# Kernel optimization log

Hardware: AMD Instinct MI355X
Metric: run time of the kernel (lower is better)

Reference implementation:

```python
"""Hybrid decoder layer: macaron SwiGLU pair around a parallel-head-group token mixer.

Each layer computes:
  x = x + 1/2 * SwiGLU(RMSNorm(x))                       (first half-step FFN)
  h = RMSNorm(x); p = h @ W_in                             (one combined input projection)
      p columns -> [q | k | v | o | i,f gates | pool channels]
      head group A (4 heads x 128): causal mLSTM matrix memory (chunkwise-parallel)
      head group B (4 channel groups x 128): causal multi-scale mean pooling minus self
  x = x + concat(A, B) @ W_out                              (one output projection)
  x = x + 1/2 * SwiGLU(RMSNorm(x))                       (second half-step FFN)
followed by a final RMSNorm.

Input  x: (BATCH, SEQ, D_MODEL) float32.
Output  : (BATCH, SEQ, D_MODEL).
"""
import jax, jax.numpy as jnp
from jax import lax

D_MODEL = 1024
BATCH = 1
SEQ = 16384
DEPTH = 1

D_MIX = D_MODEL
MLSTM_WIDTH = D_MIX // 2
N_MLSTM_HEADS = 4
HEAD_DIM = MLSTM_WIDTH // N_MLSTM_HEADS
POOL_WIDTH = D_MIX - MLSTM_WIDTH
POOL_WINDOWS = (2, 4, 8, 16)
N_POOL_GROUPS = len(POOL_WINDOWS)
POOL_GROUP_DIM = POOL_WIDTH // N_POOL_GROUPS
CONV_WIDTH = 4
CHUNK = 64
D_FF = 2816
EPS = 1e-6
OFF_QK = 0
OFF_V = 2 * MLSTM_WIDTH
OFF_O = 3 * MLSTM_WIDTH
OFF_G = 4 * MLSTM_WIDTH
OFF_P = OFF_G + 2 * N_MLSTM_HEADS
D_IN_PROJ = OFF_P + POOL_WIDTH


def rmsnorm(x, g):
    xf = x.astype(jnp.float32)
    y = xf * lax.rsqrt(jnp.mean(xf * xf, axis=-1, keepdims=True) + EPS)
    return (y * g.astype(jnp.float32)).astype(x.dtype)


def swiglu(h, w_gate, w_up, w_down):
    return (jax.nn.silu(h @ w_gate) * (h @ w_up)) @ w_down


def causal_dwconv(u, w, b):
    k_w, c = w.shape
    y = lax.conv_general_dilated(
        u, w[:, None, :].astype(u.dtype), window_strides=(1,),
        padding=[(k_w - 1, 0)], dimension_numbers=('NWC', 'WIO', 'NWC'),
        feature_group_count=c)
    return y + b.astype(u.dtype)


def mlstm_chunkwise(q, k, v, i_pre, f_pre):
    """Stabilised mLSTM, chunkwise-parallel.
    q, k, v: (B, S, H, d) float32; i_pre, f_pre: (B, S, H) float32.
    Returns (B, S, H*d)."""
    bsz, s, nh, d = q.shape
    nc = s // CHUNK
    to_chunks = lambda t: t.reshape(bsz, nc, CHUNK, nh, d).transpose(0, 3, 1, 2, 4)
    gate_chunks = lambda t: t.reshape(bsz, nc, CHUNK, nh).transpose(0, 3, 1, 2)
    qc = to_chunks(q)
    kc = to_chunks(k) * (d ** -0.5)
    vc = to_chunks(v)
    ig = gate_chunks(i_pre)
    bcum = jnp.cumsum(jax.nn.log_sigmoid(gate_chunks(f_pre)), axis=-1)

    def step(carry, inp):
        c_st, n_st, m_st = carry
        k_c, v_c, b_c, i_c = inp
        g = b_c[..., -1]
        a = g[..., None] - b_c + i_c
        m_new = jnp.maximum(g + m_st, jnp.max(a, axis=-1))
        w = jnp.exp(a - m_new[..., None])
        decay = jnp.exp(g + m_st - m_new)
        c_new = decay[..., None, None] * c_st + jnp.einsum('bhlk,bhlv->bhkv', k_c * w[..., None], v_c)
        n_new = decay[..., None] * n_st + jnp.einsum('bhl,bhlk->bhk', w, k_c)
        return (c_new, n_new, m_new), (c_st, n_st, m_st)

    init = (jnp.zeros((bsz, nh, d, d), jnp.float32),
            jnp.zeros((bsz, nh, d), jnp.float32),
            jnp.zeros((bsz, nh), jnp.float32))
    xs = (jnp.moveaxis(kc, 2, 0), jnp.moveaxis(vc, 2, 0),
          jnp.moveaxis(bcum, 2, 0), jnp.moveaxis(ig, 2, 0))
    _, (c_prev, n_prev, m_prev) = lax.scan(step, init, xs)
    c_prev = jnp.moveaxis(c_prev, 0, 2)
    n_prev = jnp.moveaxis(n_prev, 0, 2)
    m_prev = jnp.moveaxis(m_prev, 0, 2)

    causal = jnp.tril(jnp.ones((CHUNK, CHUNK), dtype=bool))
    inter_log = bcum + m_prev[..., None]
    dlog = bcum[..., :, None] - bcum[..., None, :] + ig[..., None, :]
    dlog = jnp.where(causal, dlog, -jnp.inf)
    m_t = jnp.maximum(inter_log, jnp.max(dlog, axis=-1))
    dw = jnp.exp(dlog - m_t[..., None])
    inter_w = jnp.exp(inter_log - m_t)
    scores = jnp.einsum('bhcld,bhcsd->bhcls', qc, kc) * dw
    num = (jnp.einsum('bhcls,bhcsd->bhcld', scores, vc)
           + inter_w[..., None] * jnp.einsum('bhcld,bhcdv->bhclv', qc, c_prev))
    qn = jnp.sum(scores, axis=-1) + inter_w * jnp.einsum('bhcld,bhcd->bhcl', qc, n_prev)
    den = jnp.maximum(jnp.abs(qn), jnp.exp(-m_t))
    h = num / den[..., None]
    return h.transpose(0, 2, 3, 1, 4).reshape(bsz, s, nh * d)


def multiscale_pool(u, pool_w, pool_scale):
    """u: (B, S, POOL_WIDTH). Causal trailing-window mean minus self per channel group,
    then per-group linear map and per-channel scale."""
    bsz, s, _ = u.shape
    pos = jnp.arange(1, s + 1, dtype=jnp.int32)
    outs = []
    for gi, win in enumerate(POOL_WINDOWS):
        ug = u[..., gi * POOL_GROUP_DIM:(gi + 1) * POOL_GROUP_DIM].astype(jnp.float32)
        cs = jnp.cumsum(ug, axis=1)
        lag = jnp.pad(cs, ((0, 0), (win, 0), (0, 0)))[:, :s]
        count = jnp.minimum(pos, win).astype(jnp.float32)
        outs.append((cs - lag) / count[None, :, None] - ug)
    pooled = jnp.stack(outs, axis=2)
    mixed = jnp.einsum('bsgc,gcd->bsgd', pooled, pool_w.astype(jnp.float32))
    return mixed.reshape(bsz, s, POOL_WIDTH) * pool_scale.astype(jnp.float32)


def setup_inputs(seed: int = 0) -> dict:
    key = jax.random.key(seed)
    ks = jax.random.split(key, 24)
    nrm = lambda k, shape, scale: jax.random.normal(k, shape, jnp.float32) * scale
    gain = lambda k, shape: 1.0 + 0.1 * jax.random.normal(k, shape, jnp.float32)
    col_scale = jnp.ones((D_IN_PROJ,), jnp.float32).at[OFF_G:OFF_P].set(0.1)
    w_in = nrm(ks[5], (DEPTH, D_MODEL, D_IN_PROJ), D_MODEL ** -0.5) * col_scale
    b_i = nrm(ks[6], (DEPTH, N_MLSTM_HEADS), 0.1)
    b_f = jnp.linspace(3.0, 6.0, N_MLSTM_HEADS, dtype=jnp.float32)[None, :] + nrm(ks[7], (DEPTH, N_MLSTM_HEADS), 0.1)
    return {
        "x": nrm(ks[0], (BATCH, SEQ, D_MODEL), 1.0),
        "ffn1_norm": gain(ks[1], (DEPTH, D_MODEL)),
        "ffn1_w_gate": nrm(ks[2], (DEPTH, D_MODEL, D_FF), D_MODEL ** -0.5),
        "ffn1_w_up": nrm(ks[3], (DEPTH, D_MODEL, D_FF), D_MODEL ** -0.5),
        "ffn1_w_down": nrm(ks[4], (DEPTH, D_FF, D_MODEL), D_FF ** -0.5),
        "mix_norm": gain(ks[8], (DEPTH, D_MODEL)),
        "w_in": w_in,
        "b_gates": jnp.concatenate([b_i, b_f], axis=-1),
        "conv_w": nrm(ks[9], (DEPTH, CONV_WIDTH, 2 * MLSTM_WIDTH), CONV_WIDTH ** -0.5),
        "conv_b": nrm(ks[10], (DEPTH, 2 * MLSTM_WIDTH), 0.01),
        "mh_norm": gain(ks[11], (DEPTH, MLSTM_WIDTH)),
        "pool_w": nrm(ks[12], (DEPTH, N_POOL_GROUPS, POOL_GROUP_DIM, POOL_GROUP_DIM), POOL_GROUP_DIM ** -0.5),
        "pool_scale": gain(ks[13], (DEPTH, POOL_WIDTH)),
        "w_out": nrm(ks[14], (DEPTH, D_MIX, D_MODEL), D_MIX ** -0.5),
        "ffn2_norm": gain(ks[15], (DEPTH, D_MODEL)),
        "ffn2_w_gate": nrm(ks[16], (DEPTH, D_MODEL, D_FF), D_MODEL ** -0.5),
        "ffn2_w_up": nrm(ks[17], (DEPTH, D_MODEL, D_FF), D_MODEL ** -0.5),
        "ffn2_w_down": nrm(ks[18], (DEPTH, D_FF, D_MODEL), D_FF ** -0.5),
        "final_norm": gain(ks[19], (D_MODEL,)),
    }


def reference(x, ffn1_norm, ffn1_w_gate, ffn1_w_up, ffn1_w_down, mix_norm, w_in, b_gates,
              conv_w, conv_b, mh_norm, pool_w, pool_scale, w_out, ffn2_norm, ffn2_w_gate,
              ffn2_w_up, ffn2_w_down, final_norm):
    bsz, s, _ = x.shape
    for l in range(DEPTH):
        x = x + 0.5 * swiglu(rmsnorm(x, ffn1_norm[l]), ffn1_w_gate[l], ffn1_w_up[l], ffn1_w_down[l])

        h = rmsnorm(x, mix_norm[l])
        proj = h @ w_in[l]
        qk = jax.nn.silu(causal_dwconv(proj[..., OFF_QK:OFF_V], conv_w[l], conv_b[l]))
        q = qk[..., :MLSTM_WIDTH].astype(jnp.float32).reshape(bsz, s, N_MLSTM_HEADS, HEAD_DIM)
        k = qk[..., MLSTM_WIDTH:].astype(jnp.float32).reshape(bsz, s, N_MLSTM_HEADS, HEAD_DIM)
        v = proj[..., OFF_V:OFF_O].astype(jnp.float32).reshape(bsz, s, N_MLSTM_HEADS, HEAD_DIM)
        o_gate = jax.nn.sigmoid(proj[..., OFF_O:OFF_G].astype(jnp.float32))
        gates = proj[..., OFF_G:OFF_P].astype(jnp.float32) + b_gates[l].astype(jnp.float32)
        i_pre = gates[..., :N_MLSTM_HEADS]
        f_pre = gates[..., N_MLSTM_HEADS:]

        hm = mlstm_chunkwise(q, k, v, i_pre, f_pre).reshape(bsz, s, N_MLSTM_HEADS, HEAD_DIM)
        hm = hm * lax.rsqrt(jnp.mean(hm * hm, axis=-1, keepdims=True) + EPS)
        hm = o_gate * (hm.reshape(bsz, s, MLSTM_WIDTH) * mh_norm[l].astype(jnp.float32))

        hp = multiscale_pool(proj[..., OFF_P:], pool_w[l], pool_scale[l])

        mix = jnp.concatenate([hm, hp], axis=-1).astype(x.dtype) @ w_out[l]
        x = x + mix

        x = x + 0.5 * swiglu(rmsnorm(x, ffn2_norm[l]), ffn2_w_gate[l], ffn2_w_up[l], ffn2_w_down[l])
    return rmsnorm(x, final_norm)
```

## Files before the change

### kernel.hip

```cpp
#include <hip/hip_runtime.h>
#include <hip/hip_cooperative_groups.h>
#include <cstdio>
#include <cstdint>
namespace cg = cooperative_groups;

#define LAS __attribute__((address_space(3)))
typedef unsigned short bf16;
typedef short bf16x8 __attribute__((ext_vector_type(8)));
typedef float f32x4 __attribute__((ext_vector_type(4)));
typedef unsigned u32x4 __attribute__((ext_vector_type(4)));
typedef unsigned u32x2 __attribute__((ext_vector_type(2)));

constexpr int S = 16384, DM = 1024, DFF = 2816, NPROJ = 2816  , DINP = 2568;
constexpr int NCH = 256, CL = 64, NH = 4, HD = 128;
constexpr float EPS = 1e-6f;

constexpr size_t MiB = 1u << 20;
constexpr size_t WS_SS0 = 0 * MiB, WS_SS1 = 1 * MiB, WS_SS2 = 2 * MiB, WS_SS3 = 3 * MiB;
constexpr size_t WS_GATES = 4 * MiB;
constexpr size_t WS_DN = 4 * MiB + 512 * 1024;
constexpr size_t WS_BAR = 5 * MiB + 512 * 1024;
constexpr size_t WS_PCNT = WS_BAR + 16384;
constexpr size_t WS_SC = 5 * MiB;
constexpr size_t WS_WGU1 = 6 * MiB;
// ... 459 lines not shown
        if (it < N_F) {
            const int wi = it, nblk = wi & 15, cgp = (wi >> 4) & 15, g = wi >> 8, n = nblk * 64 + lane, c0 = cgp * 8;
            float a[8];
#pragma unroll
            for (int e = 0; e < 8; ++e) a[e] = 0.f;
            const float* pw = p.poolw + (size_t)(g * 128 + c0) * 128; const float* ps = p.pools + g * 128; const float* wo = p.wout + (size_t)(512 + g * 128) * DM + n;
            for (int d0 = 0; d0 < 128; d0 += 32) {
                float wv[32];
#pragma unroll
                for (int dd = 0; dd < 32; ++dd) wv[dd] = wo[(size_t)(d0 + dd) * DM];
#pragma unroll
                for (int dd = 0; dd < 32; ++dd) { const float w = wv[dd] * ps[d0 + dd];
#pragma unroll
                    for (int e = 0; e < 8; ++e) a[e] += pw[e * 128 + d0 + dd] * w; }
            }
            u32x4 o; o.x = pk2(a[0], a[1]); o.y = pk2(a[2], a[3]); o.z = pk2(a[4], a[5]); o.w = pk2(a[6], a[7]);
            *(u32x4*)(WOUT + (size_t)n * DM + 512 + g * 128 + c0) = o;
            continue;
        }
        it -= N_F;
        {
            const int idx = it * 64 + lane, rr = idx >> 7, kc = (idx & 127) * 8;
            u32x4 o = (u32x4){0u, 0u, 0u, 0u};
            if (rr < 8) {
                float v[8];
#pragma unroll
                for (int e = 0; e < 8; ++e) v[e] = p.win[(size_t)(kc + e) * DINP + 2048 + rr] * p.nmix[kc + e];
                o.x = pk2(v[0], v[1]); o.y = pk2(v[2], v[3]); o.z = pk2(v[4], v[5]); o.w = pk2(v[6], v[7]);
            }
            *(u32x4*)(WIN + (size_t)(2560 + rr) * DM + kc) = o;
        }
    }
}
__device__ __forceinline__ void p0_prologue(const Params& p, LAS unsigned char* lds, int G) {
    const int tid = threadIdx.x, lane = tid & 63, wave = __builtin_amdgcn_readfirstlane(tid >> 6);
    LAS float* scr = (LAS float*)(lds + wave * 8448);
    const int gw = blockIdx.x * 8 + wave, NGW = G * 8;
    cvt_gu(p, 0, scr, lane, gw, NGW);
    bf16* XB = (bf16*)(p.ws + WS_XB); float* SS0 = (float*)(p.ws + WS_SS0);
    for (int m0 = gw * 4; m0 < S; m0 += NGW * 4) {
        f32x4 v[4][4];
#pragma unroll
        for (int rr = 0; rr < 4; ++rr) { const f32x4* xr = (const f32x4*)(p.x + (size_t)(m0 + rr) * DM) + lane;
#pragma unroll
            for (int j = 0; j < 4; ++j) v[rr][j] = __builtin_nontemporal_load(xr + 64 * j); }
#pragma unroll
        for (int rr = 0; rr < 4; ++rr) {
            float s = 0.f;
#pragma unroll
            for (int j = 0; j < 4; ++j) s += (v[rr][j][0] * v[rr][j][0] + v[rr][j][1] * v[rr][j][1]) + (v[rr][j][2] * v[rr][j][2] + v[rr][j][3] * v[rr][j][3]);
            s = wave_sum(s);
            u32x2* o8 = (u32x2*)(XB + (size_t)(m0 + rr) * DM) + lane;
#pragma unroll
            for (int j = 0; j < 4; ++j) { u32x2 w; w.x = pk2(v[rr][j][0], v[rr][j][1]); w.y = pk2(v[rr][j][2], v[rr][j][3]); o8[64 * j] = w; }
            if (lane < 16) SS0[(size_t)(m0 + rr) * 16 + lane] = lane == 0 ? s : 0.f;
        }
    }
}
__device__ __forceinline__ bool slack_rank(int nwg, int G, int& gw, int& NGW) {
    const int imax = (nwg - 1) / G, cb = nwg - imax * G;
    if ((int)blockIdx.x < cb || cb >= G) return false;
    gw = ((int)blockIdx.x - cb) * 8 + (int)__builtin_amdgcn_readfirstlane(threadIdx.x >> 6); NGW = (G - cb) * 8; return true;
}

constexpr int L_QS = 0, L_KS = 17408, L_VT = 34816, L_CT = 53248, L_PS = 88064, L_OS = 97280, L_SM = 114688;
constexpr int QP = 136, TP = 72;

__device__ __forceinline__ int tsw(int row, int col) { return row * TP + (col ^ (((row >> 3) & 7) << 3)); }
__device__ __forceinline__ void unpack8(const u32x4 v, float (&f)[8]) {
    f[0] = __uint_as_float(v.x << 16); f[1] = __uint_as_float(v.x & 0xffff0000u); f[2] = __uint_as_float(v.y << 16); f[3] = __uint_as_float(v.y & 0xffff0000u);
    f[4] = __uint_as_float(v.z << 16); f[5] = __uint_as_float(v.z & 0xffff0000u); f[6] = __uint_as_float(v.w << 16); f[7] = __uint_as_float(v.w & 0xffff0000u);
}
__device__ __forceinline__ void conv8(const bf16* proj, int t, int ch, const float* cw, const float* cb, float sc, float (&o)[8]) {
    { const f32x4 b0 = *(const f32x4*)(cb + ch), b1 = *(const f32x4*)(cb + ch + 4);
      o[0] = b0[0]; o[1] = b0[1]; o[2] = b0[2]; o[3] = b0[3]; o[4] = b1[0]; o[5] = b1[1]; o[6] = b1[2]; o[7] = b1[3]; }
#pragma unroll
    for (int w = 0; w < 4; ++w) {
        const int tr = t - 3 + w;
        if (tr >= 0) {
            const u32x4 raw = *(const u32x4*)(proj + (size_t)tr * NPROJ + ch); float xv[8]; unpack8(raw, xv);
            const f32x4 w0 = *(const f32x4*)(cw + w * 1024 + ch), w1 = *(const f32x4*)(cw + w * 1024 + ch + 4);
            o[0] += w0[0] * xv[0]; o[1] += w0[1] * xv[1]; o[2] += w0[2] * xv[2]; o[3] += w0[3] * xv[3];
            o[4] += w1[0] * xv[4]; o[5] += w1[1] * xv[5]; o[6] += w1[2] * xv[6]; o[7] += w1[3] * xv[7];
        }
    }
#pragma unroll
    for (int e = 0; e < 8; ++e) o[e] = o[e] * sc * __builtin_amdgcn_rcpf(1.0f + __expf(-o[e]));
}
__device__ __forceinline__ void conv4x8(const bf16* proj, int t, int ch, const float* cw, const float* cb, float sc, float (&o)[4][8]) {
    u32x4 raw[7];
#pragma unroll
    for (int i = 0; i < 7; ++i) { const int tr = t - 3 + i; raw[i] = tr >= 0 ? *(const u32x4*)(proj + (size_t)tr * NPROJ + ch) : (u32x4){0u, 0u, 0u, 0u}; }
    { const f32x4 b0 = *(const f32x4*)(cb + ch), b1 = *(const f32x4*)(cb + ch + 4);
#pragma unroll
      for (int j = 0; j < 4; ++j) { o[j][0] = b0[0]; o[j][1] = b0[1]; o[j][2] = b0[2]; o[j][3] = b0[3]; o[j][4] = b1[0]; o[j][5] = b1[1]; o[j][6] = b1[2]; o[j][7] = b1[3]; } }
#pragma unroll
    for (int w = 0; w < 4; ++w) {
        const f32x4 w0 = *(const f32x4*)(cw + w * 1024 + ch), w1 = *(const f32x4*)(cw + w * 1024 + ch + 4);
        const float wv[8] = {w0[0], w0[1], w0[2], w0[3], w1[0], w1[1], w1[2], w1[3]};
#pragma unroll
        for (int j = 0; j < 4; ++j) { float xv[8]; unpack8(raw[j + w], xv);
#pragma unroll
            for (int e = 0; e < 8; ++e) o[j][e] += wv[e] * xv[e]; }
    }
#pragma unroll
    for (int j = 0; j < 4; ++j)
#pragma unroll
        for (int e = 0; e < 8; ++e) o[j][e] = o[j][e] * sc * __builtin_amdgcn_rcpf(1.0f + __expf(-o[j][e]));
}
__device__ __forceinline__ u32x4 pack8(const float (&v)[8]) { u32x4 o; o.x = pk2(v[0], v[1]); o.y = pk2(v[2], v[3]); o.z = pk2(v[4], v[5]); o.w = pk2(v[6], v[7]); return o; }

__device__ __forceinline__ void m1_phase(const Params& p, unsigned char* ldsg, int G) {
    const int tid = threadIdx.x, lane = tid & 63, wave = __builtin_amdgcn_readfirstlane(tid >> 6), fr = lane & 15, fq = lane >> 4;
    const int half = wave >> 2, hw = wave & 3, htid = tid & 255;
    unsigned char* ws = p.ws;
    const bf16* PROJ = (const bf16*)(ws + WS_HB); const float* GATES = (const float*)(ws + WS_GATES);
    bf16* DCB = (bf16*)p.out; bf16* QKC = (bf16*)((unsigned char*)p.out + 32 * MiB); float* DN = (float*)(ws + WS_DN); float* GARR = (float*)(ws + WS_SC); float* AMAXARR = GARR + 1024;
    bf16* KT = (bf16*)(ldsg + half * 40960); bf16* VT = KT + 128 * TP; float* sW = (float*)(ldsg + half * 40960 + 36864);
    for (int r = blockIdx.x; r < NCH * NH / 2; r += G) {
        const int c = r >> 1, h = 2 * (r & 1) + half, u = c * 4 + h, t0 = c * CL;
        if (hw == 0) {
            const float ig = GATES[(size_t)(t0 + lane) * 8 + h], fp = GATES[(size_t)(t0 + lane) * 8 + 4 + h];
            const float b = wave_incl_sum(log_sigmoid_f(fp), lane);
            const float g = __shfl(b, 63);
            const float a = g - b + ig;
            const float amax = wave_max(a);
            sW[lane] = expf(a - amax);
            if (lane == 0) { GARR[h * NCH + c] = g; AMAXARR[h * NCH + c] = amax; }
        }
        const int rg = htid >> 4, cgp = htid & 15, l0 = 4 * rg;
        float kk[4][8];
        {
            float qv[4][8];
            conv4x8(PROJ, t0 + l0, h * HD + cgp * 8, p.convw, p.convb, 1.0f, qv);
#pragma unroll
            for (int j = 0; j < 4; ++j) *(u32x4*)(QKC + (size_t)(t0 + l0 + j) * DM + h * HD + cgp * 8) = pack8(qv[j]);
        }
        asm volatile("" ::: "memory");
        conv4x8(PROJ, t0 + l0, 512 + h * HD + cgp * 8, p.convw, p.convb, 0.08838834764831845f, kk);
#pragma unroll
        for (int j = 0; j < 4; ++j) *(u32x4*)(QKC + (size_t)(t0 + l0 + j) * DM + 512 + h * HD + cgp * 8) = pack8(kk[j]);
        {
            u32x4 rv[4];
#pragma unroll
            for (int j = 0; j < 4; ++j) rv[j] = *(const u32x4*)(PROJ + (size_t)(t0 + l0 + j) * NPROJ + 1024 + h * HD + cgp * 8);
#pragma unroll
            for (int e = 0; e < 8; ++e) {
                const unsigned sh = (e & 1) * 16;
                u32x2 o; o.x = ((rv[0][e >> 1] >> sh) & 0xffffu) | (((rv[1][e >> 1] >> sh) & 0xffffu) << 16); o.y = ((rv[2][e >> 1] >> sh) & 0xffffu) | (((rv[3][e >> 1] >> sh) & 0xffffu) << 16);
                *(u32x2*)(VT + tsw(cgp * 8 + e, l0)) = o;
            }
        }
        __syncthreads();
        {
            const f32x4 w4 = *(const f32x4*)(sW + l0);
#pragma unroll
            for (int e = 0; e < 8; ++e) { u32x2 o; o.x = pk2(kk[0][e] * w4[0], kk[1][e] * w4[1]); o.y = pk2(kk[2][e] * w4[2], kk[3][e] * w4[3]); *(u32x2*)(KT + tsw(cgp * 8 + e, l0)) = o; }
        }
        __syncthreads();
        {
            bf16x8 av[2][2];
#pragma unroll
            for (int mi = 0; mi < 2; ++mi)
#pragma unroll
                for (int ks = 0; ks < 2; ++ks) av[mi][ks] = *(const bf16x8*)(VT + tsw(16 * (2 * hw + mi) + fr, ks * 32 + fq * 8));
#pragma unroll
            for (int nt = 0; nt < 8; ++nt) {
                bf16x8 bk[2];
#pragma unroll
                for (int ks = 0; ks < 2; ++ks) bk[ks] = *(const bf16x8*)(KT + tsw(16 * nt + fr, ks * 32 + fq * 8));
#pragma unroll
                for (int mi = 0; mi < 2; ++mi) {
                    f32x4 acc = (f32x4){0.f, 0.f, 0.f, 0.f};
#pragma unroll
                    for (int ks = 0; ks < 2; ++ks) acc = __builtin_amdgcn_mfma_f32_16x16x32_bf16(bk[ks], av[mi][ks], acc, 0, 0, 0);
                    u32x2 o; o.x = pk2(acc[0], acc[1]); o.y = pk2(acc[2], acc[3]);
                    { const int vd = 16 * (2 * hw + mi) + fr; *(u32x2*)(DCB + ((size_t)((h * 64 + (vd >> 1)) * NCH + c) << 8) + (vd & 1) * 128 + 16 * nt + fq * 4) = o; }
                }
            }
            if (htid < 128) { float s = 0.f;
#pragma unroll 8
                for (int l = 0; l < 64; ++l) s += bf2f(KT[htid * TP + l]);
                DN[(size_t)(h * NCH + c) * 128 + htid] = s; }
        }
        __syncthreads();
    }
    bf16* MIX = (bf16*)(ws + WS_MIX);
    for (int rb = blockIdx.x; rb < S / 64; rb += G) {
        const int cg8 = tid & 63, rg = tid >> 6, ch0 = cg8 * 8, gi = ch0 >> 7, win = 2 << gi, tq = rb * 64 + rg * 8;
        const bf16* up = PROJ + 2048 + ch0;
        u32x4 slot[23];
#pragma unroll
        for (int s = 0; s < 23; ++s) { const int row = tq - 15 + s; slot[s] = (s + win >= 16 && row >= 0) ? *(const u32x4*)(up + (size_t)row * NPROJ) : (u32x4){0u, 0u, 0u, 0u}; }
        float sum[8];
#pragma unroll
        for (int e = 0; e < 8; ++e) sum[e] = 0.f;
#pragma unroll
        for (int s = 0; s < 15; ++s) { float xv[8]; unpack8(slot[s], xv); const bool in = (s + win > 15);
#pragma unroll
            for (int e = 0; e < 8; ++e) sum[e] += in ? xv[e] : 0.f; }
#pragma unroll
        for (int i = 0; i < 8; ++i) {
            float ut[8]; unpack8(slot[15 + i], ut);
#pragma unroll
            for (int e = 0; e < 8; ++e) sum[e] += ut[e];
            const int t = tq + i; const float inv = 1.0f / (float)((t + 1) < win ? (t + 1) : win);
            float o[8];
#pragma unroll
            for (int e = 0; e < 8; ++e) o[e] = sum[e] * inv - ut[e];
            *(u32x4*)(MIX + (size_t)t * DM + 512 + ch0) = pack8(o);
            if (i < 7) {
                u32x4 d;
#pragma unroll
                for (int q = 0; q < 4; ++q) d[q] = gi == 0 ? slot[14 + i][q] : gi == 1 ? slot[12 + i][q] : gi == 2 ? slot[8 + i][q] : slot[i][q];
                float dv[8]; unpack8(d, dv);
#pragma unroll
                for (int e = 0; e < 8; ++e) sum[e] -= dv[e];
            }
        }
    }
}

__device__ __forceinline__ void m2_phase(const Params& p, unsigned char* ldsg, int G) {
    const int tid = threadIdx.x, lane = tid & 63, wave = __builtin_amdgcn_readfirstlane(tid >> 6);
    unsigned char* ws = p.ws;
    bf16* DCB = (bf16*)p.out; float* DN = (float*)(ws + WS_DN); const float* GARR = (const float*)(ws + WS_SC); const float* AMAXARR = GARR + 1024; float* MPREV = (float*)(ws + WS_SC) + 2048;
    float* sA = (float*)ldsg; float* sB = sA + 256; float* sAseg = sA + 512; float* sTot = sA + 1024;
    for (int it = blockIdx.x; it < 256; it += G) {
        const int h = it >> 6, slice = it & 63, c0 = 32 * wave;
        u32x2 x[32];
        char* ub = (char*)DCB + (((size_t)((h * 64 + slice) * NCH + c0) << 8) * 2);
        const unsigned loff = (unsigned)lane * 8u;
#pragma unroll
        for (int i = 0; i < 32; ++i) x[i] = *(const u32x2*)(ub + (size_t)i * 512 + loff);
        if (wave == 0) {
            const f32x4 g4 = *(const f32x4*)(GARR + h * NCH + 4 * lane), a4 = *(const f32x4*)(AMAXARR + h * NCH + 4 * lane);
            const float tot = (g4[0] + g4[1]) + (g4[2] + g4[3]);
            const float inc = wave_incl_sum(tot, lane); const float pbase = inc - tot;
            float P[5]; P[0] = pbase; P[1] = P[0] + g4[0]; P[2] = P[1] + g4[1]; P[3] = P[2] + g4[2]; P[4] = P[3] + g4[3];
            float z[4];
#pragma unroll
            for (int i = 0; i < 4; ++i) z[i] = a4[i] - P[i + 1];
            const float zl = fmaxf(fmaxf(z[0], z[1]), fmaxf(z[2], z[3]));
            const float zi = wave_incl_max(zl, lane); float zprev = __shfl_up(zi, 1); if (lane == 0) zprev = 0.f; zprev = fmaxf(zprev, 0.f);
            float Z = zprev;
#pragma unroll
            for (int i = 0; i < 4; ++i) {
                const float m = P[i] + Z; const float Zn = fmaxf(Z, z[i]); const float mn = P[i + 1] + Zn;
                sA[4 * lane + i] = expf(g4[i] + m - mn); sB[4 * lane + i] = expf(a4[i] - mn);
                if (slice == 0) MPREV[h * NCH + 4 * lane + i] = m;
                Z = Zn;
            }
        }
        __syncthreads();
        {
            float l0 = 0.f, l1 = 0.f, l2 = 0.f, l3 = 0.f, ap = 1.f;
#pragma unroll
            for (int i = 0; i < 32; ++i) { const float a = sA[c0 + i], b = sB[c0 + i];
                l0 = a * l0 + b * __uint_as_float(x[i].x << 16); l1 = a * l1 + b * __uint_as_float(x[i].x & 0xffff0000u);
                l2 = a * l2 + b * __uint_as_float(x[i].y << 16); l3 = a * l3 + b * __uint_as_float(x[i].y & 0xffff0000u); ap *= a; }
            *(f32x4*)(sTot + wave * 256 + lane * 4) = (f32x4){l0, l1, l2, l3};
            if (lane == 0) sAseg[wave] = ap;
        }
        __syncthreads();
        {
            float l0 = 0.f, l1 = 0.f, l2 = 0.f, l3 = 0.f;
            for (int j = 0; j < wave; ++j) { const float a = sAseg[j]; const f32x4 tv = *(const f32x4*)(sTot + j * 256 + lane * 4);
                l0 = a * l0 + tv[0]; l1 = a * l1 + tv[1]; l2 = a * l2 + tv[2]; l3 = a * l3 + tv[3]; }
#pragma unroll
            for (int i = 0; i < 32; ++i) { const float a = sA[c0 + i], b = sB[c0 + i];
                u32x2 o; o.x = pk2(l0, l1); o.y = pk2(l2, l3); *(u32x2*)(ub + (size_t)i * 512 + loff) = o;
                l0 = a * l0 + b * __uint_as_float(x[i].x << 16); l1 = a * l1 + b * __uint_as_float(x[i].x & 0xffff0000u);
                l2 = a * l2 + b * __uint_as_float(x[i].y << 16); l3 = a * l3 + b * __uint_as_float(x[i].y & 0xffff0000u); }
        }
        if (slice == 0) {
            __syncthreads();
            typedef float f32x2 __attribute__((ext_vector_type(2)));
            char* nb = (char*)DN + ((size_t)(h * NCH + c0) * 128) * 4;
            f32x2 y[32];
#pragma unroll
            for (int i = 0; i < 32; ++i) y[i] = *(const f32x2*)(nb + (size_t)i * 512 + loff);
            f32x2 l = (f32x2){0.f, 0.f};
#pragma unroll
            for (int i = 0; i < 32; ++i) l = l * sA[c0 + i] + y[i] * sB[c0 + i];
            *(f32x2*)(sTot + wave * 256 + lane * 2) = l;
            __syncthreads();
            l = (f32x2){0.f, 0.f};
            for (int j = 0; j < wave; ++j) l = l * sAseg[j] + *(const f32x2*)(sTot + j * 256 + lane * 2);
#pragma unroll
            for (int i = 0; i < 32; ++i) { *(f32x2*)(nb + (size_t)i * 512 + loff) = l; l = l * sA[c0 + i] + y[i] * sB[c0 + i]; }
        }
        __syncthreads();
    }
}

__device__ __forceinline__ void m3_phase(const Params& p, unsigned char* ldsg, int G) {
    const int tid = threadIdx.x, lane = tid & 63, wave = __builtin_amdgcn_readfirstlane(tid >> 6), fr = lane & 15, fq = lane >> 4;
    unsigned char* ws = p.ws;
    const bf16* PROJ = (const bf16*)(ws + WS_HB); const float* GATES = (const float*)(ws + WS_GATES); const bf16* QKC = (const bf16*)((const unsigned char*)p.out + 32 * MiB);
    const bf16* CPB = (const bf16*)p.out; const float* DN = (const float*)(ws + WS_DN); const float* MPREV = (const float*)(ws + WS_SC) + 2048;
    bf16* MIX = (bf16*)(ws + WS_MIX);
    bf16* Qs = (bf16*)(ldsg + L_QS); bf16* Ks = (bf16*)(ldsg + L_KS); bf16* VT = (bf16*)(ldsg + L_VT); bf16* CTs = (bf16*)(ldsg + L_CT); bf16* Ps = (bf16*)(ldsg + L_PS); bf16* Os = (bf16*)(ldsg + L_OS);
    float* sU = (float*)(ldsg + L_SM); float* sM = sU + 64; float* sIW = sU + 128; float* sEMT = sU + 192; float* sRS = sU + 256; float* sQN = sU + 320; float* sHS = sU + 384; float* sN = sU + 448;
    for (int u = blockIdx.x; u < NCH * NH; u += G) {
        const int c = u >> 2, h = u & 3, t0 = c * CL;
        {
            const int r = tid >> 4, cgp = tid & 15;
            u32x4 gq[2], gk[2], gv[2], go[2], gc[4];
#pragma unroll
            for (int pass = 0; pass < 2; ++pass) { const size_t t = t0 + r + 32 * pass;
                gq[pass] = *(const u32x4*)(QKC + t * DM + h * HD + cgp * 8); gk[pass] = *(const u32x4*)(QKC + t * DM + 512 + h * HD + cgp * 8);
                gv[pass] = *(const u32x4*)(PROJ + t * NPROJ + 1024 + h * HD + cgp * 8); go[pass] = *(const u32x4*)(PROJ + t * NPROJ + 1536 + h * HD + cgp * 8); }
#pragma unroll
            for (int i = 0; i < 4; ++i) { const int idx = tid + 512 * i; gc[i] = *(const u32x4*)(CPB + ((size_t)((h * 64 + (idx >> 5)) * NCH + c) << 8) + (idx & 31) * 8); }
            if (wave == 0) {
                const float ig = GATES[(size_t)(t0 + lane) * 8 + h], fp = GATES[(size_t)(t0 + lane) * 8 + 4 + h];
                const float b = wave_incl_sum(log_sigmoid_f(fp), lane);
                const float uu = ig - b;
                const float U = wave_incl_max(uu, lane);
                const float mp = MPREV[h * NCH + c];
                const float M = fmaxf(mp, U);
                sU[lane] = uu; sM[lane] = M; sIW[lane] = expf(mp - M); sEMT[lane] = expf(-(b + M)); sRS[lane] = 0.f; sHS[lane] = 0.f;
            } else if (wave == 1) {
                sN[lane] = DN[(size_t)(h * NCH + c) * 128 + lane]; sN[lane + 64] = DN[(size_t)(h * NCH + c) * 128 + 64 + lane];
            }
#pragma unroll
            for (int pass = 0; pass < 2; ++pass) { const int l = r + 32 * pass;
                *(u32x4*)(Qs + l * QP + cgp * 8) = gq[pass]; *(u32x4*)(Ks + l * QP + cgp * 8) = gk[pass]; *(u32x4*)(Os + l * QP + cgp * 8) = go[pass];
#pragma unroll
                for (int e = 0; e < 8; ++e) VT[tsw(cgp * 8 + e, l)] = (bf16)(gv[pass][e >> 1] >> ((e & 1) * 16)); }
#pragma unroll
            for (int i = 0; i < 4; ++i) { const int idx = tid + 512 * i, vd = idx >> 4, kc = (idx & 15) * 8; *(u32x4*)(CTs + vd * QP + kc) = gc[i]; }
        }
        __syncthreads();
        {
            const int l = tid >> 3, part = tid & 7; float s = 0.f;
#pragma unroll
            for (int e = 0; e < 16; ++e) s += bf2f(Qs[l * QP + part * 16 + e]) * sN[part * 16 + e];
            s += __shfl_xor(s, 1); s += __shfl_xor(s, 2); s += __shfl_xor(s, 4);
            if (part == 0) sQN[l] = s;
        }
        const int lt = wave >> 1;
        {
            bf16x8 aq[4];
#pragma unroll
            for (int ks = 0; ks < 4; ++ks) aq[ks] = *(const bf16x8*)(Qs + (16 * lt + fr) * QP + ks * 32 + fq * 8);
            float rs[4] = {0.f, 0.f, 0.f, 0.f};
#pragma unroll
            for (int si = 0; si < 2; ++si) {
                const int st = 2 * (wave & 1) + si;
                f32x4 acc = (f32x4){0.f, 0.f, 0.f, 0.f};
#pragma unroll
                for (int ks = 0; ks < 4; ++ks) { const bf16x8 b = *(const bf16x8*)(Ks + (16 * st + fr) * QP + ks * 32 + fq * 8); acc = __builtin_amdgcn_mfma_f32_16x16x32_bf16(aq[ks], b, acc, 0, 0, 0); }
                const int s = 16 * st + fr; const float us = sU[s];
#pragma unroll
                for (int j = 0; j < 4; ++j) { const int l = 16 * lt + fq * 4 + j; const float val = (s <= l) ? acc[j] * expf(us - sM[l]) : 0.f; Ps[l * TP + s] = (bf16)f2bf(val); rs[j] += val; }
            }
#pragma unroll
            for (int j = 0; j < 4; ++j) { float v = rs[j]; v += __shfl_xor(v, 1); v += __shfl_xor(v, 2); v += __shfl_xor(v, 4); v += __shfl_xor(v, 8); if (fr == 0) atomicAdd(&sRS[16 * lt + fq * 4 + j], v); }
        }
        __syncthreads();
        {
            f32x4 a1[4], a2[4];
#pragma unroll
            for (int n = 0; n < 4; ++n) { a1[n] = (f32x4){0.f, 0.f, 0.f, 0.f}; a2[n] = (f32x4){0.f, 0.f, 0.f, 0.f}; }
#pragma unroll
            for (int ks = 0; ks < 2; ++ks) { const bf16x8 a = *(const bf16x8*)(Ps + (16 * lt + fr) * TP + ks * 32 + fq * 8);
#pragma unroll
                for (int n = 0; n < 4; ++n) { const int nt = 4 * (wave & 1) + n; const bf16x8 b = *(const bf16x8*)(VT + tsw(16 * nt + fr, ks * 32 + fq * 8)); a1[n] = __builtin_amdgcn_mfma_f32_16x16x32_bf16(a, b, a1[n], 0, 0, 0); } }
#pragma unroll
            for (int ks = 0; ks < 4; ++ks) { const bf16x8 a = *(const bf16x8*)(Qs + (16 * lt + fr) * QP + ks * 32 + fq * 8);
#pragma unroll
                for (int n = 0; n < 4; ++n) { const int nt = 4 * (wave & 1) + n; const bf16x8 b = *(const bf16x8*)(CTs + (16 * nt + fr) * QP + ks * 32 + fq * 8); a2[n] = __builtin_amdgcn_mfma_f32_16x16x32_bf16(a, b, a2[n], 0, 0, 0); } }
#pragma unroll
            for (int j = 0; j < 4; ++j) {
                const int l = 16 * lt + fq * 4 + j; const float iw = sIW[l]; const float qn = sRS[l] + iw * sQN[l];
                const float den = fmaxf(fabsf(qn), sEMT[l]); const float inv = 1.0f / den; float hs = 0.f;
#pragma unroll
                for (int n = 0; n < 4; ++n) { const float v = (a1[n][j] + iw * a2[n][j]) * inv; hs += v * v; Ks[l * QP + 16 * (4 * (wave & 1) + n) + fr] = (bf16)f2bf(v); }
                hs += __shfl_xor(hs, 1); hs += __shfl_xor(hs, 2); hs += __shfl_xor(hs, 4); hs += __shfl_xor(hs, 8);
                if (fr == 0) atomicAdd(&sHS[l], hs);
            }
        }
        __syncthreads();
        {
            const int r = tid >> 4, cgp = tid & 15;
            const f32x4 n0 = *(const f32x4*)(p.mhn + h * HD + cgp * 8), n1 = *(const f32x4*)(p.mhn + h * HD + cgp * 8 + 4);
            const float nn[8] = {n0[0], n0[1], n0[2], n0[3], n1[0], n1[1], n1[2], n1[3]};
#pragma unroll
            for (int pass = 0; pass < 2; ++pass) { const int l = r + 32 * pass; const float rinv = 1.0f / sqrtf(sHS[l] * (1.0f / 128.0f) + EPS);
                float hv[8], ov[8], o[8]; unpack8(*(const u32x4*)(Ks + l * QP + cgp * 8), hv); unpack8(*(const u32x4*)(Os + l * QP + cgp * 8), ov);
#pragma unroll
                for (int e = 0; e < 8; ++e) o[e] = hv[e] * rinv * nn[e] * __builtin_amdgcn_rcpf(1.0f + __expf(-ov[e]));
                *(u32x4*)(MIX + (size_t)(t0 + l) * DM + h * HD + cgp * 8) = pack8(o); }
        }
        __syncthreads();
    }
}

#define XB_TMO      128
#define XB_XCNT(j)  (256  + 64 * (j))
#define XB_XSUB(j)  (1280 + 64 * (j))
#define XB_XGEN(j)  (2304 + 64 * (j))
#define XB_TOP      3328
#define XB_TOPGEN   3392
#define XCD_BAR_WORDS 3456
#define XB_SPIN_CAP (1u << 18)
__device__ __forceinline__ unsigned xb_ld(unsigned* p)              { return __hip_atomic_load(p, __ATOMIC_RELAXED, __HIP_MEMORY_SCOPE_AGENT); }
__device__ __forceinline__ unsigned xb_add(unsigned* p, unsigned v) { return __hip_atomic_fetch_add(p, v, __ATOMIC_RELAXED, __HIP_MEMORY_SCOPE_AGENT); }
__device__ __forceinline__ unsigned xb_xcc_id() { return (unsigned)__builtin_amdgcn_s_getreg((3 << 11) | 20) & 0xFu; }
#define XB_SPIN(cond, bar) do { unsigned _sp = 0; while (cond) { __builtin_amdgcn_s_sleep(1); \
    if ((++_sp & 255u) == 0u) { if (xb_ld(&(bar)[XB_TMO])) break; if (_sp > XB_SPIN_CAP) { atomicAdd(&(bar)[XB_TMO], 1u); break; } } } } while (0)
struct XcdBarrier { unsigned* bar; unsigned x; volatile LAS unsigned* st; };
__device__ __forceinline__ XcdBarrier xcd_barrier_post(unsigned* bar, volatile LAS unsigned* st) {
    XcdBarrier b; b.bar = bar; b.x = xb_xcc_id(); b.st = st;
    if (threadIdx.x == 0) (void)xb_add(&bar[XB_XCNT(b.x)], 1u);
    return b;
}
__device__ __forceinline__ void xcd_barrier_complete(unsigned* bar, unsigned x, unsigned& nloc, unsigned& nx) {
    const unsigned G = gridDim.x * gridDim.y * gridDim.z;
    unsigned sum, cnt, mine, sp = 0u;
    for (;;) {
        sum = 0u; cnt = 0u; mine = 0u;
#pragma unroll
        for (unsigned j = 0; j < 16; ++j) { const unsigned c = xb_ld(&bar[XB_XCNT(j)]); sum += c; cnt += (c > 0u) ? 1u : 0u; mine = (j == x) ? c : mine; }
        if (sum == G) break;
        __builtin_amdgcn_s_sleep(1);
        if ((++sp & 255u) == 0u) { if (xb_ld(&bar[XB_TMO])) break; if (sp > XB_SPIN_CAP) { atomicAdd(&bar[XB_TMO], 1u); break; } }
    }
    nloc = mine > 0u ? mine : 1u; nx = cnt > 0u ? cnt : 1u;
}
__device__ __forceinline__ void xcd_barrier(const XcdBarrier& b) {
    asm volatile("s_waitcnt vmcnt(0)" ::: "memory");
    __syncthreads();
    if (threadIdx.x == 0) {
        unsigned* bar = b.bar;
        __builtin_amdgcn_s_waitcnt(0);
        unsigned nloc = b.st[0], nx = b.st[1];
        if (nloc == 0u) { xcd_barrier_complete(bar, b.x, nloc, nx); b.st[0] = nloc; b.st[1] = nx; }
        const unsigned old = xb_add(&bar[XB_XSUB(b.x)], 1u);
        const unsigned gen = old / nloc;
        if (old + 1u == (gen + 1u) * nloc) {
            __builtin_amdgcn_fence(__ATOMIC_RELEASE, "agent");
            asm volatile("s_waitcnt vmcnt(0)" ::: "memory");
            const unsigned og = xb_add(&bar[XB_TOP], 1u);
            const unsigned tg = og / nx;
            if (og + 1u == (tg + 1u) * nx) xb_add(&bar[XB_TOPGEN], 1u);
            else XB_SPIN(xb_ld(&bar[XB_TOPGEN]) == tg, bar);
            __builtin_amdgcn_fence(__ATOMIC_ACQUIRE, "agent");
            xb_add(&bar[XB_XGEN(b.x)], 1u);
            asm volatile("s_waitcnt vmcnt(0)" ::: "memory");
        } else {
            XB_SPIN(xb_ld(&bar[XB_XGEN(b.x)]) == gen, bar);
            __builtin_amdgcn_fence(__ATOMIC_ACQUIRE, "agent");
            asm volatile("s_waitcnt vmcnt(0)" ::: "memory");
        }
    }
    __syncthreads();
}

__device__ __forceinline__ int fill_rtab(const pg8::StaticOrder& so, const float* ss, LAS float* rtab) {
    pg8::Unit u0; int pm0 = -1;
    if (so.next(0, u0)) { pm0 = u0.pm; if (threadIdx.x < 256) rtab[threadIdx.x] = pg8::row_rstd(ss, pm0 * 256 + (int)threadIdx.x); }
    __syncthreads();
    return pm0;
}
__global__ void __launch_bounds__(512, 2) fwd_megakernel(Params p) {
    extern __shared__ __attribute__((aligned(16))) unsigned char lds[];
    cg::grid_group grid = cg::this_grid();
    LAS unsigned char* ldsl = (LAS unsigned char*)lds;
    const int G = gridDim.x;
    unsigned char* ws = p.ws;
    bf16* XB = (bf16*)(ws + WS_XB); bf16* HB = (bf16*)(ws + WS_HB); bf16* MIX = (bf16*)(ws + WS_MIX);
    float* SS0 = (float*)(ws + WS_SS0); float* SS1 = (float*)(ws + WS_SS1); float* SS2 = (float*)(ws + WS_SS2); float* SS3 = (float*)(ws + WS_SS3);

    unsigned* barw = (unsigned*)(ws + WS_BAR);
    LAS float* rtab = (LAS float*)(ldsl + LDS_RTAB);
    volatile LAS unsigned* bst = (volatile LAS unsigned*)(ldsl + 131072);
    if (threadIdx.x < 2) bst[threadIdx.x] = 0u;
    if (p.ws == nullptr) grid.sync();
    {
        unsigned* flag = barw + 16384 - 64;
        constexpr unsigned MAGIC = 0x600DF1A6u;
        if (blockIdx.x == 0) {
            for (int i = threadIdx.x; i < 16384 - 64; i += 512) barw[i] = 0u;
            __threadfence(); __syncthreads();
            if (threadIdx.x == 0) { asm volatile("s_waitcnt vmcnt(0)" ::: "memory"); __hip_atomic_store(flag, MAGIC, __ATOMIC_RELEASE, __HIP_MEMORY_SCOPE_AGENT); }
        } else if (threadIdx.x == 0) {
            unsigned sp = 0; while (__hip_atomic_load(flag, __ATOMIC_RELAXED, __HIP_MEMORY_SCOPE_AGENT) != MAGIC) { __builtin_amdgcn_s_sleep(1); if (++sp > (1u << 22)) break; }
            __builtin_amdgcn_fence(__ATOMIC_ACQUIRE, "agent");
        }
        __syncthreads();
    }
    const XcdBarrier xb = xcd_barrier_post(barw, bst);
#define GSYNC() xcd_barrier(xb)
    p0_prologue(p, ldsl, G);
    GSYNC();
    if (blockIdx.x == 0 && threadIdx.x == 0) __hip_atomic_store(barw + 16384 - 64, 0u, __ATOMIC_RELAXED, __HIP_MEMORY_SCOPE_AGENT);
    { pg8::Gemm g{XB, (const bf16*)(ws + WS_WGU1), S, 2 * DFF, DM}; pg8::StaticOrder so; so.init(S, 2 * DFF, G, (int)blockIdx.x);
      const int pm0 = fill_rtab(so, SS0, rtab); pg8::EpiSwiGLU E{HB, DFF, SS0, rtab, pm0}; pg8::gemm_phase<pg8::EpiSwiGLU, pg8::StaticOrder, true, true>(ldsl, g, so, E); }
    { int sgw, sng; if (slack_rank((S / 256) * (2 * DFF / 256), G, sgw, sng)) { LAS float* scr = (LAS float*)(ldsl + (threadIdx.x >> 6) * 8448); const int lane = threadIdx.x & 63;
        slack1_items(p, scr, lane, sgw, sng); } }
    GSYNC();
    { pg8::Gemm g{HB, (const bf16*)(ws + WS_WD1), S, DM, DFF}; pg8::StaticOrder so; so.init(S, DM, G, (int)blockIdx.x);
      pg8::EpiResid<true> E{nullptr, XB, SS1, 0.5f}; pg8::gemm_phase<pg8::EpiResid<true>, pg8::StaticOrder, true, true>(ldsl, g, so, E); }
    GSYNC();
    { pg8::Gemm g{XB, (const bf16*)(ws + WS_WIN), S, NPROJ, DM}; pg8::StaticOrder so; so.init(S, NPROJ, G, (int)blockIdx.x);
      const int pm0 = fill_rtab(so, SS1, rtab); pg8::EpiProj E{HB, NPROJ, SS1, (float*)(ws + WS_GATES), p.bg, 10, rtab, pm0}; pg8::gemm_phase<pg8::EpiProj, pg8::StaticOrder, true, true>(ldsl, g, so, E); }
    { int sgw, sng; if (slack_rank((S / 256) * (NPROJ / 256), G, sgw, sng)) { LAS float* scr = (LAS float*)(ldsl + (threadIdx.x >> 6) * 8448); cvt_gu(p, 1, scr, threadIdx.x & 63, sgw, sng); } }
    GSYNC();
    m1_phase(p, lds, G);
    GSYNC();
    m2_phase(p, lds, G);
    GSYNC();
    m3_phase(p, lds, G);
    GSYNC();
    { pg8::Gemm g{MIX, (const bf16*)(ws + WS_WOUT), S, DM, DM}; pg8::StaticOrder so; so.init(S, DM, G, (int)blockIdx.x);
      pg8::EpiResid<true> E{nullptr, XB, SS2, 1.0f}; pg8::gemm_phase<pg8::EpiResid<true>, pg8::StaticOrder, true, true>(ldsl, g, so, E); }
    GSYNC();
    { pg8::Gemm g{XB, (const bf16*)(ws + WS_WGU2), S, 2 * DFF, DM}; pg8::StaticOrder so; so.init(S, 2 * DFF, G, (int)blockIdx.x);
      const int pm0 = fill_rtab(so, SS2, rtab); pg8::EpiSwiGLU E{HB, DFF, SS2, rtab, pm0}; pg8::gemm_phase<pg8::EpiSwiGLU, pg8::StaticOrder, true, true>(ldsl, g, so, E); }
    { int sgw, sng; if (slack_rank((S / 256) * (2 * DFF / 256), G, sgw, sng)) cvt_down(p, 1, (LAS float*)(ldsl + (threadIdx.x >> 6) * 8448), threadIdx.x & 63, sgw, sng); }
    GSYNC();
    { pg8::Gemm g{HB, (const bf16*)(ws + WS_WD2), S, DM, DFF}; pg8::StaticOrder so; so.init(S, DM, G, (int)blockIdx.x);
      pg8::EpiFinal E{XB, p.out, SS3, (unsigned*)(ws + WS_PCNT), p.nf, 0.5f}; pg8::gemm_phase<pg8::EpiFinal, pg8::StaticOrder, true, true>(ldsl, g, so, E); }
}

extern "C" void kernel_launch(void* const* d_in, const int* in_sizes, int n_in, void* d_out, int out_size, void* d_ws, size_t ws_size, hipStream_t stream) {
    static int grid_blocks = 0;
    if (grid_blocks == 0) {
        if (n_in != 19 || out_size != S * DM || ws_size < WS_END) { fprintf(stderr, "kernel_launch: unexpected problem (n_in %d, out %d, ws %zu)\n", n_in, out_size, ws_size); grid_blocks = -1; return; }
        int dev = 0, cus = 0, per_cu = 0;
        (void)hipGetDevice(&dev);
        (void)hipDeviceGetAttribute(&cus, hipDeviceAttributeMultiprocessorCount, dev);
        if (hipFuncSetAttribute((const void*)fwd_megakernel, hipFuncAttributeMaxDynamicSharedMemorySize, LDS_BYTES) != hipSuccess) { fprintf(stderr, "kernel_launch: hipFuncSetAttribute failed\n"); grid_blocks = -1; return; }
        if (hipOccupancyMaxActiveBlocksPerMultiprocessor(&per_cu, (const void*)fwd_megakernel, 512, LDS_BYTES) != hipSuccess || per_cu < 1) { fprintf(stderr, "kernel_launch: occupancy query gave %d\n", per_cu); per_cu = 1; }
        (void)hipGetLastError();
        grid_blocks = cus * 1;
        if (grid_blocks <= 0) grid_blocks = 256;
    }
    if (grid_blocks < 0) return;
    Params p{};
    p.x = (const float*)d_in[0]; p.n1 = (const float*)d_in[1]; p.wg1 = (const float*)d_in[2]; p.wu1 = (const float*)d_in[3]; p.wd1 = (const float*)d_in[4];
    p.nmix = (const float*)d_in[5]; p.win = (const float*)d_in[6]; p.bg = (const float*)d_in[7]; p.convw = (const float*)d_in[8]; p.convb = (const float*)d_in[9]; p.mhn = (const float*)d_in[10];
    p.poolw = (const float*)d_in[11]; p.pools = (const float*)d_in[12]; p.wout = (const float*)d_in[13]; p.n2 = (const float*)d_in[14]; p.wg2 = (const float*)d_in[15]; p.wu2 = (const float*)d_in[16]; p.wd2 = (const float*)d_in[17]; p.nf = (const float*)d_in[18];
    p.out = (float*)d_out; p.ws = (unsigned char*)d_ws;
    void* args[] = {&p};
    hipError_t e = hipLaunchCooperativeKernel((const void*)fwd_megakernel, dim3(grid_blocks), dim3(512), args, LDS_BYTES, stream);
    if (e != hipSuccess) fprintf(stderr, "cooperative launch failed: %s (grid %d)\n", hipGetErrorString(e), grid_blocks);
}
```

Before: 768.4 us.

## Prefetch next mLSTM chunk's global loads across iterations and use LDS-only barriers

The mLSTM intra-chunk phase now issues the global loads for the next (chunk, head) work unit into registers right after staging the current one into LDS. This lets memory latency overlap with the current unit's MFMA work. The __syncthreads calls become a barrier that waits only on LDS counters (lgkmcnt), so the outstanding prefetch loads do not stall the barriers. It also vectorises the q·n dot product and swaps exact exp, divide and sqrt for fast intrinsics, which costs more registers and gives slightly less accurate math.

Result: no change. 762.9 us (-0.7%).

```diff
diff --git a/kernel.hip b/kernel.hip
--- a/kernel.hip
+++ b/kernel.hip
@@ -785,27 +785,29 @@
     bf16* MIX = (bf16*)(ws + WS_MIX);
     bf16* Qs = (bf16*)(ldsg + L_QS); bf16* Ks = (bf16*)(ldsg + L_KS); bf16* VT = (bf16*)(ldsg + L_VT); bf16* CTs = (bf16*)(ldsg + L_CT); bf16* Ps = (bf16*)(ldsg + L_PS); bf16* Os = (bf16*)(ldsg + L_OS);
     float* sU = (float*)(ldsg + L_SM); float* sM = sU + 64; float* sIW = sU + 128; float* sEMT = sU + 192; float* sRS = sU + 256; float* sQN = sU + 320; float* sHS = sU + 384; float* sN = sU + 448;
+#define LBAR() do { asm volatile("s_waitcnt lgkmcnt(0)" ::: "memory"); __builtin_amdgcn_s_barrier(); asm volatile("" ::: "memory"); } while (0)
+    u32x4 gq[2], gk[2], gv[2], go[2], gc[4]; float g_ig = 0.f, g_fp = 0.f, g_mp = 0.f, g_n0 = 0.f, g_n1 = 0.f;
+#define M3_ISSUE(uu) do { const int c_ = (uu) >> 2, h_ = (uu) & 3, t0_ = c_ * CL, r_ = tid >> 4, cgp_ = tid & 15; \
+        _Pragma("unroll") for (int pass = 0; pass < 2; ++pass) { const size_t t = t0_ + r_ + 32 * pass; \
+            gq[pass] = *(const u32x4*)(QKC + t * DM + h_ * HD + cgp_ * 8); gk[pass] = *(const u32x4*)(QKC + t * DM + 512 + h_ * HD + cgp_ * 8); \
+            gv[pass] = *(const u32x4*)(PROJ + t * NPROJ + 1024 + h_ * HD + cgp_ * 8); go[pass] = *(const u32x4*)(PROJ + t * NPROJ + 1536 + h_ * HD + cgp_ * 8); } \
+        _Pragma("unroll") for (int i = 0; i < 4; ++i) { const int idx = tid + 512 * i; gc[i] = *(const u32x4*)(CPB + ((size_t)((h_ * 64 + (idx >> 5)) * NCH + c_) << 8) + (idx & 31) * 8); } \
+        g_ig = GATES[(size_t)(t0_ + lane) * 8 + h_]; g_fp = GATES[(size_t)(t0_ + lane) * 8 + 4 + h_]; g_mp = MPREV[h_ * NCH + c_]; \
+        g_n0 = DN[(size_t)(h_ * NCH + c_) * 128 + lane]; g_n1 = DN[(size_t)(h_ * NCH + c_) * 128 + 64 + lane]; } while (0)
+    if ((int)blockIdx.x < NCH * NH) M3_ISSUE((int)blockIdx.x);
     for (int u = blockIdx.x; u < NCH * NH; u += G) {
         const int c = u >> 2, h = u & 3, t0 = c * CL;
         {
             const int r = tid >> 4, cgp = tid & 15;
-            u32x4 gq[2], gk[2], gv[2], go[2], gc[4];
-#pragma unroll
-            for (int pass = 0; pass < 2; ++pass) { const size_t t = t0 + r + 32 * pass;
-                gq[pass] = *(const u32x4*)(QKC + t * DM + h * HD + cgp * 8); gk[pass] = *(const u32x4*)(QKC + t * DM + 512 + h * HD + cgp * 8);
-                gv[pass] = *(const u32x4*)(PROJ + t * NPROJ + 1024 + h * HD + cgp * 8); go[pass] = *(const u32x4*)(PROJ + t * NPROJ + 1536 + h * HD + cgp * 8); }
-#pragma unroll
-            for (int i = 0; i < 4; ++i) { const int idx = tid + 512 * i; gc[i] = *(const u32x4*)(CPB + ((size_t)((h * 64 + (idx >> 5)) * NCH + c) << 8) + (idx & 31) * 8); }
             if (wave == 0) {
-                const float ig = GATES[(size_t)(t0 + lane) * 8 + h], fp = GATES[(size_t)(t0 + lane) * 8 + 4 + h];
-                const float b = wave_incl_sum(log_sigmoid_f(fp), lane);
-                const float uu = ig - b;
+                const float b = wave_incl_sum(log_sigmoid_f(g_fp), lane);
+                const float uu = g_ig - b;
                 const float U = wave_incl_max(uu, lane);
-                const float mp = MPREV[h * NCH + c];
+                const float mp = g_mp;
                 const float M = fmaxf(mp, U);
                 sU[lane] = uu; sM[lane] = M; sIW[lane] = expf(mp - M); sEMT[lane] = expf(-(b + M)); sRS[lane] = 0.f; sHS[lane] = 0.f;
             } else if (wave == 1) {
-                sN[lane] = DN[(size_t)(h * NCH + c) * 128 + lane]; sN[lane + 64] = DN[(size_t)(h * NCH + c) * 128 + 64 + lane];
+                sN[lane] = g_n0; sN[lane + 64] = g_n1;
             }
 #pragma unroll
             for (int pass = 0; pass < 2; ++pass) { const int l = r + 32 * pass;
@@ -814,12 +816,15 @@
                 for (int e = 0; e < 8; ++e) VT[tsw(cgp * 8 + e, l)] = (bf16)(gv[pass][e >> 1] >> ((e & 1) * 16)); }
 #pragma unroll
             for (int i = 0; i < 4; ++i) { const int idx = tid + 512 * i, vd = idx >> 4, kc = (idx & 15) * 8; *(u32x4*)(CTs + vd * QP + kc) = gc[i]; }
-        }
-        __syncthreads();
+            { const int un = (u + G < NCH * NH) ? u + G : u; M3_ISSUE(un); }
+        }
+        LBAR();
         {
             const int l = tid >> 3, part = tid & 7; float s = 0.f;
-#pragma unroll
-            for (int e = 0; e < 16; ++e) s += bf2f(Qs[l * QP + part * 16 + e]) * sN[part * 16 + e];
+            float qa[8], qb[8]; unpack8(*(const u32x4*)(Qs + l * QP + part * 16), qa); unpack8(*(const u32x4*)(Qs + l * QP + part * 16 + 8), qb);
+            const f32x4 n0 = *(const f32x4*)(sN + part * 16), n1 = *(const f32x4*)(sN + part * 16 + 4), n2 = *(const f32x4*)(sN + part * 16 + 8), n3 = *(const f32x4*)(sN + part * 16 + 12);
+            s = ((qa[0] * n0[0] + qa[1] * n0[1]) + (qa[2] * n0[2] + qa[3] * n0[3])) + ((qa[4] * n1[0] + qa[5] * n1[1]) + (qa[6] * n1[2] + qa[7] * n1[3]))
+              + ((qb[0] * n2[0] + qb[1] * n2[1]) + (qb[2] * n2[2] + qb[3] * n2[3])) + ((qb[4] * n3[0] + qb[5] * n3[1]) + (qb[6] * n3[2] + qb[7] * n3[3]));
             s += __shfl_xor(s, 1); s += __shfl_xor(s, 2); s += __shfl_xor(s, 4);
             if (part == 0) sQN[l] = s;
         }
@@ -837,12 +842,12 @@
                 for (int ks = 0; ks < 4; ++ks) { const bf16x8 b = *(const bf16x8*)(Ks + (16 * st + fr) * QP + ks * 32 + fq * 8); acc = __builtin_amdgcn_mfma_f32_16x16x32_bf16(aq[ks], b, acc, 0, 0, 0); }
                 const int s = 16 * st + fr; const float us = sU[s];
 #pragma unroll
-                for (int j = 0; j < 4; ++j) { const int l = 16 * lt + fq * 4 + j; const float val = (s <= l) ? acc[j] * expf(us - sM[l]) : 0.f; Ps[l * TP + s] = (bf16)f2bf(val); rs[j] += val; }
+                for (int j = 0; j < 4; ++j) { const int l = 16 * lt + fq * 4 + j; const float val = (s <= l) ? acc[j] * __expf(us - sM[l]) : 0.f; Ps[l * TP + s] = (bf16)f2bf(val); rs[j] += val; }
             }
 #pragma unroll
             for (int j = 0; j < 4; ++j) { float v = rs[j]; v += __shfl_xor(v, 1); v += __shfl_xor(v, 2); v += __shfl_xor(v, 4); v += __shfl_xor(v, 8); if (fr == 0) atomicAdd(&sRS[16 * lt + fq * 4 + j], v); }
         }
-        __syncthreads();
+        LBAR();
         {
             f32x4 a1[4], a2[4];
 #pragma unroll
@@ -858,28 +863,30 @@
 #pragma unroll
             for (int j = 0; j < 4; ++j) {
                 const int l = 16 * lt + fq * 4 + j; const float iw = sIW[l]; const float qn = sRS[l] + iw * sQN[l];
-                const float den = fmaxf(fabsf(qn), sEMT[l]); const float inv = 1.0f / den; float hs = 0.f;
+                const float den = fmaxf(fabsf(qn), sEMT[l]); const float inv = __builtin_amdgcn_rcpf(den); float hs = 0.f;
 #pragma unroll
                 for (int n = 0; n < 4; ++n) { const float v = (a1[n][j] + iw * a2[n][j]) * inv; hs += v * v; Ks[l * QP + 16 * (4 * (wave & 1) + n) + fr] = (bf16)f2bf(v); }
                 hs += __shfl_xor(hs, 1); hs += __shfl_xor(hs, 2); hs += __shfl_xor(hs, 4); hs += __shfl_xor(hs, 8);
                 if (fr == 0) atomicAdd(&sHS[l], hs);
             }
         }
-        __syncthreads();
+        LBAR();
         {
             const int r = tid >> 4, cgp = tid & 15;
             const f32x4 n0 = *(const f32x4*)(p.mhn + h * HD + cgp * 8), n1 = *(const f32x4*)(p.mhn + h * HD + cgp * 8 + 4);
             const float nn[8] = {n0[0], n0[1], n0[2], n0[3], n1[0], n1[1], n1[2], n1[3]};
 #pragma unroll
-            for (int pass = 0; pass < 2; ++pass) { const int l = r + 32 * pass; const float rinv = 1.0f / sqrtf(sHS[l] * (1.0f / 128.0f) + EPS);
+            for (int pass = 0; pass < 2; ++pass) { const int l = r + 32 * pass; const float rinv = __builtin_amdgcn_rsqf(sHS[l] * (1.0f / 128.0f) + EPS);
                 float hv[8], ov[8], o[8]; unpack8(*(const u32x4*)(Ks + l * QP + cgp * 8), hv); unpack8(*(const u32x4*)(Os + l * QP + cgp * 8), ov);
 #pragma unroll
                 for (int e = 0; e < 8; ++e) o[e] = hv[e] * rinv * nn[e] * __builtin_amdgcn_rcpf(1.0f + __expf(-ov[e]));
                 *(u32x4*)(MIX + (size_t)(t0 + l) * DM + h * HD + cgp * 8) = pack8(o); }
         }
-        __syncthreads();
-    }
-}
+        LBAR();
+    }
+}
+#undef M3_ISSUE
+#undef LBAR
 
 #define XB_TMO      128
 #define XB_XCNT(j)  (256  + 64 * (j))
```
